# Performance work log

Measured on AMD Instinct MI355X. Metric: run time of the kernel, lower is better.

Reference implementation:

```python
import jax
import jax.numpy as jnp
from jax import lax
import numpy as np

D_MODEL = 1024
BATCH = 8
SEQ = 8192
DEPTH = 2

GLA_HEADS = 4
GLA_DK = 64
GLA_DV = 128
GLA_GATE_RANK = 16
GLA_GATE_TEMP = 16.0
GLA_CHUNK = 64
NSA_HEADS = 8
NSA_KV_GROUPS = 2
NSA_HPG = NSA_HEADS // NSA_KV_GROUPS
NSA_DH = 64
NSA_CMP_BLOCK = 32
NSA_CMP_STRIDE = 16
NSA_CMP_HIDDEN = 128
NSA_SEL_BLOCK = 64
NSA_TOPN = 16
NSA_WINDOW = 512
NSA_QBLOCK = 128
NSA_BRANCHES = 3
SGU_WIDTH = 2 * D_MODEL
SGU_GROUPS = 8
SGU_CHUNK = 128
FFN_HIDDEN = 4 * D_MODEL
NORM_EPS = 1e-6
NEG_BIG = -1e30
POS_BIG = 1e30

EVEN_PROJ_SIZES = (GLA_HEADS * GLA_DK, GLA_HEADS * GLA_DK, GLA_HEADS * GLA_DV, GLA_GATE_RANK, GLA_HEADS * GLA_DV, NSA_HEADS * NSA_DH, NSA_KV_GROUPS * NSA_DH, NSA_KV_GROUPS * NSA_DH, NSA_KV_GROUPS * NSA_DH, NSA_KV_GROUPS * NSA_DH, NSA_KV_GROUPS * NSA_DH, NSA_KV_GROUPS * NSA_DH, NSA_HEADS * NSA_BRANCHES)
EVEN_PROJ_WIDTH = sum(EVEN_PROJ_SIZES)
EVEN_MIX_WIDTH = GLA_HEADS * GLA_DV + NSA_HEADS * NSA_DH


def _rms_norm(x, g):
    xf = x.astype(jnp.float32)
    y = xf * lax.rsqrt(jnp.mean(xf * xf, axis=-1, keepdims=True) + NORM_EPS)
    return (y * g).astype(x.dtype)


def _masked_softmax(s, mask):
    m = mask.astype(jnp.float32)
    s = jnp.where(mask, s, NEG_BIG)
    p = jnp.exp(s - jnp.max(s, axis=-1, keepdims=True)) * m
    return p / jnp.maximum(jnp.sum(p, axis=-1, keepdims=True), 1e-30)


def _squared_relu_mlp(x, w1, w2):
    h = jax.nn.relu(x @ w1)
    return (h * h) @ w2


def _gla(q, k, v, g_lr, r, w_gate, b_gate, norm_g):
    f32 = jnp.float32
    bsz, seq, _ = q.shape
    c = GLA_CHUNK
    nc = seq // c
    glog = jax.nn.log_sigmoid((g_lr @ w_gate + b_gate).astype(f32)) / GLA_GATE_TEMP

    def chunks(t, d):
        return t.astype(f32).reshape(bsz, nc, c, GLA_HEADS, d).transpose(0, 3, 1, 2, 4)

    qc = chunks(q, GLA_DK) * (GLA_DK ** -0.5)
    kc = chunks(k, GLA_DK)
    vc = chunks(v, GLA_DV)
    b = jnp.cumsum(chunks(glog, GLA_DK), axis=3)
    b_last = b[:, :, :, -1:, :]
    q_t = qc * jnp.exp(b)
    k_t = kc * jnp.exp(-b)
    k_end = kc * jnp.exp(b_last - b)
    causal = jnp.tril(jnp.ones((c, c), dtype=bool))
    a = jnp.where(causal, jnp.einsum('bhnid,bhnjd->bhnij', q_t, k_t), 0.0)
    o_intra = jnp.einsum('bhnij,bhnjv->bhniv', a, vc)
    ds = jnp.einsum('bhnjd,bhnjv->bhndv', k_end, vc)
    decay = jnp.exp(b_last[:, :, :, 0, :])

    def step(state, inp):
        dec, d = inp
        return dec[..., None] * state + d, state

    s0 = jnp.zeros((bsz, GLA_HEADS, GLA_DK, GLA_DV), f32)
    _, s_prev = lax.scan(step, s0, (jnp.moveaxis(decay, 2, 0), jnp.moveaxis(ds, 2, 0)))
    s_prev = jnp.moveaxis(s_prev, 0, 2)
    o = o_intra + jnp.einsum('bhnid,bhndv->bhniv', q_t, s_prev)
    o = o.transpose(0, 2, 3, 1, 4).reshape(bsz, seq, GLA_HEADS, GLA_DV)
    o = o * lax.rsqrt(jnp.mean(o * o, axis=-1, keepdims=True) + NORM_EPS) * norm_g
    o = o.reshape(bsz, seq, GLA_HEADS * GLA_DV) * jax.nn.silu(r.astype(f32))
    return o.astype(q.dtype)


def _nsa(q, kc, vc, ks, vs, kw, vw, gate_logits, cmp_pos, cmp_w1, cmp_w2):
    f32 = jnp.float32
    bsz, seq, _ = q.shape
    g_n, hpg, dh, qb_len, w = NSA_KV_GROUPS, NSA_HPG, NSA_DH, NSA_QBLOCK, NSA_WINDOW
    n_qb = seq // qb_len
    n_cmp = (seq - NSA_CMP_BLOCK) // NSA_CMP_STRIDE + 1
    n_sel = seq // NSA_SEL_BLOCK
    topn = min(NSA_TOPN, n_sel)
    scale = dh ** -0.5

    def kv_heads(t):
        return t.reshape(bsz, seq, g_n, dh)

    cmp_idx = jnp.arange(n_cmp)[:, None] * NSA_CMP_STRIDE + jnp.arange(NSA_CMP_BLOCK)[None, :]

    def compress(t, i):
        blocks = kv_heads(t)[:, cmp_idx] + cmp_pos[i][None, None, :, None, :]
        blocks = blocks.transpose(0, 3, 1, 2, 4).reshape(bsz, g_n, n_cmp, NSA_CMP_BLOCK * dh)
        return jax.nn.gelu(blocks @ cmp_w1[i]) @ cmp_w2[i]

    k_cmp = compress(kc, 0)
    v_cmp = compress(vc, 1)
    cmp_start = jnp.arange(n_cmp) * NSA_CMP_STRIDE
    cmp_end = cmp_start + NSA_CMP_BLOCK - 1
    sel_start = jnp.arange(n_sel) * NSA_SEL_BLOCK
    overlap = ((cmp_start[:, None] < sel_start[None, :] + NSA_SEL_BLOCK)
               & (cmp_start[:, None] + NSA_CMP_BLOCK > sel_start[None, :])).astype(f32)

    k_sel = kv_heads(ks).reshape(bsz, n_sel, NSA_SEL_BLOCK, g_n, dh).transpose(0, 3, 1, 2, 4)
    v_sel = kv_heads(vs).reshape(bsz, n_sel, NSA_SEL_BLOCK, g_n, dh).transpose(0, 3, 1, 2, 4)
    pad = ((0, 0), (0, 0), (w, 0), (0, 0))
    k_win = jnp.pad(kv_heads(kw).transpose(0, 2, 1, 3), pad)
    v_win = jnp.pad(kv_heads(vw).transpose(0, 2, 1, 3), pad)

    qb = (q * scale).reshape(bsz, n_qb, qb_len, g_n, hpg, dh).transpose(1, 0, 3, 4, 2, 5)
    gb = jax.nn.sigmoid(gate_logits.astype(f32)).reshape(bsz, n_qb, qb_len, g_n, hpg, NSA_BRANCHES)
    gb = gb.transpose(1, 0, 3, 4, 2, 5)
    b_ix = jnp.arange(bsz)[:, None, None, None]
    g_ix = jnp.arange(g_n)[None, :, None, None]
    within = jnp.arange(NSA_SEL_BLOCK)
    win_off = jnp.arange(qb_len + w)
    sel_j = jnp.arange(n_sel)

    def block(args):
        n, qn, gn = args
        t = n * qb_len + jnp.arange(qb_len)
        s_c = jnp.einsum('bghqd,bgcd->bghqc', qn, k_cmp).astype(f32)
        p_c = _masked_softmax(s_c, cmp_end[None, :] <= t[:, None])
        o_c = jnp.einsum('bghqc,bgcd->bghqd', p_c.astype(v_cmp.dtype), v_cmp)
        imp = jnp.einsum('bgqc,cj->bgqj', jnp.sum(p_c, axis=2), overlap)
        cur = t // NSA_SEL_BLOCK
        forced = (sel_j[None, :] == 0) | (sel_j[None, :] == cur[:, None]) | (sel_j[None, :] == cur[:, None] - 1)
        allowed = sel_start[None, :] <= t[:, None]
        score = jnp.where(forced, POS_BIG, jnp.where(allowed, imp, NEG_BIG))
        top_val, top_idx = lax.top_k(score, topn)
        blk_ok = top_val > 0.5 * NEG_BIG
        k_g = k_sel[b_ix, g_ix, top_idx]
        v_g = v_sel[b_ix, g_ix, top_idx]
        kpos = top_idx[..., None] * NSA_SEL_BLOCK + within
        ok = blk_ok[..., None] & (kpos <= t[None, None, :, None, None])
        s_s = jnp.einsum('bghqd,bgqnkd->bghqnk', qn, k_g).astype(f32)
        s_s = s_s.reshape(bsz, g_n, hpg, qb_len, topn * NSA_SEL_BLOCK)
        p_s = _masked_softmax(s_s, ok.reshape(bsz, g_n, 1, qb_len, topn * NSA_SEL_BLOCK))
        p_s = p_s.reshape(bsz, g_n, hpg, qb_len, topn, NSA_SEL_BLOCK).astype(v_g.dtype)
        o_s = jnp.einsum('bghqnk,bgqnkd->bghqd', p_s, v_g)
        k_w = lax.dynamic_slice_in_dim(k_win, n * qb_len, qb_len + w, axis=2)
        v_w = lax.dynamic_slice_in_dim(v_win, n * qb_len, qb_len + w, axis=2)
        kpos_w = n * qb_len - w + win_off
        ok_w = (kpos_w[None, :] >= 0) & (kpos_w[None, :] <= t[:, None]) & (kpos_w[None, :] > t[:, None] - w)
        s_w = jnp.einsum('bghqd,bgkd->bghqk', qn, k_w).astype(f32)
        p_w = _masked_softmax(s_w, ok_w)
        o_w = jnp.einsum('bghqk,bgkd->bghqd', p_w.astype(v_w.dtype), v_w)
        out = gn[..., 0:1] * o_c + gn[..., 1:2] * o_s + gn[..., 2:3] * o_w
        return out.astype(q.dtype)

    o = lax.map(block, (jnp.arange(n_qb), qb, gb))
    return o.transpose(1, 0, 4, 2, 3, 5).reshape(bsz, seq, NSA_HEADS * dh)


def _even_mixer(x, w_in, w_out, gla_w_gate, gla_b_gate, gla_norm, nsa_gate_b, nsa_cmp_pos, nsa_cmp_w1, nsa_cmp_w2):
    offsets = [int(o) for o in np.cumsum(EVEN_PROJ_SIZES)[:-1]]
    gq, gk, gv, glr, gr, nq, kc, vc, ks, vs, kw, vw, ng = jnp.split(x @ w_in, offsets, axis=-1)
    o_a = _gla(gq, gk, gv, glr, gr, gla_w_gate, gla_b_gate, gla_norm)
    o_b = _nsa(nq, kc, vc, ks, vs, kw, vw, ng + nsa_gate_b, nsa_cmp_pos, nsa_cmp_w1, nsa_cmp_w2)
    return jnp.concatenate([o_a, o_b], axis=-1) @ w_out


def _sgu_mixer(x, w_in, ln_g, ln_b, w_s, b_s, w_out):
    bsz, seq, _ = x.shape
    h = jax.nn.gelu(x @ w_in)
    u, v = jnp.split(h, 2, axis=-1)
    vf = v.astype(jnp.float32)
    mu = jnp.mean(vf, axis=-1, keepdims=True)
    var = jnp.mean((vf - mu) ** 2, axis=-1, keepdims=True)
    v = ((vf - mu) * lax.rsqrt(var + NORM_EPS) * ln_g + ln_b).astype(x.dtype)
    n_ch = seq // SGU_CHUNK
    v = v.reshape(bsz, n_ch, SGU_CHUNK, SGU_GROUPS, SGU_WIDTH // SGU_GROUPS)
    w_causal = jnp.where(jnp.tril(jnp.ones((SGU_CHUNK, SGU_CHUNK), dtype=bool)), w_s, 0.0)
    mixed = jnp.einsum('gts,bnsgc->bntgc', w_causal, v) + b_s.T[:, :, None]
    y = u * mixed.reshape(bsz, seq, SGU_WIDTH)
    return y @ w_out


def setup_inputs(seed: int = 0) -> dict:
    key = jax.random.key(seed)
    k = jax.random.split(key, 20)
    ne = (DEPTH + 1) // 2
    no = DEPTH // 2
    f32 = jnp.float32

    def normal(kk, shape):
        return jax.random.normal(kk, shape, f32)

    def dense(kk, shape, fan_in):
        return normal(kk, shape) * (fan_in ** -0.5)

    return {
        'x': normal(k[0], (BATCH, SEQ, D_MODEL)),
        'norm_g': 1.0 + 0.05 * normal(k[1], (DEPTH, 4, D_MODEL)),
        'ffn_w1': dense(k[2], (DEPTH, D_MODEL, FFN_HIDDEN), D_MODEL),
        'ffn_w2': dense(k[3], (DEPTH, FFN_HIDDEN, D_MODEL), FFN_HIDDEN),
        'e_w_in': dense(k[4], (ne, D_MODEL, EVEN_PROJ_WIDTH), D_MODEL),
        'e_w_out': dense(k[5], (ne, EVEN_MIX_WIDTH, D_MODEL), EVEN_MIX_WIDTH),
        'gla_w_gate': dense(k[6], (ne, GLA_GATE_RANK, GLA_HEADS * GLA_DK), GLA_GATE_RANK),
        'gla_b_gate': 0.1 * normal(k[7], (ne, GLA_HEADS * GLA_DK)),
        'gla_norm': 1.0 + 0.05 * normal(k[8], (ne, GLA_HEADS, GLA_DV)),
        'nsa_gate_b': 0.1 * normal(k[9], (ne, NSA_HEADS * NSA_BRANCHES)),
        'nsa_cmp_pos': 0.1 * normal(k[10], (ne, 2, NSA_CMP_BLOCK, NSA_DH)),
        'nsa_cmp_w1': dense(k[11], (ne, 2, NSA_CMP_BLOCK * NSA_DH, NSA_CMP_HIDDEN), NSA_CMP_BLOCK * NSA_DH),
        'nsa_cmp_w2': dense(k[12], (ne, 2, NSA_CMP_HIDDEN, NSA_DH), NSA_CMP_HIDDEN),
        'o_w_in': dense(k[13], (no, D_MODEL, 2 * SGU_WIDTH), D_MODEL),
        'o_ln_g': 1.0 + 0.05 * normal(k[14], (no, SGU_WIDTH)),
        'o_ln_b': 0.02 * normal(k[15], (no, SGU_WIDTH)),
        'o_w_s': dense(k[16], (no, SGU_GROUPS, SGU_CHUNK, SGU_CHUNK), SGU_CHUNK),
# ... rest of the reference not shown
```

## Files before the change

### kernel.hip

```cpp
#include <hip/hip_runtime.h>
#include <hip/hip_cooperative_groups.h>
#include <cstdio>
namespace cg = cooperative_groups;

#ifndef MEGA
#define MEGA 1
#endif

typedef unsigned short bf16_t;
typedef short bf16x8 __attribute__((ext_vector_type(8)));
typedef short s16x4 __attribute__((ext_vector_type(4)));
typedef float f32x16 __attribute__((ext_vector_type(16)));
typedef float f32v2 __attribute__((ext_vector_type(2)));
typedef __bf16 bf16v2 __attribute__((ext_vector_type(2)));
typedef unsigned u32x4 __attribute__((ext_vector_type(4)));
typedef unsigned u32x2 __attribute__((ext_vector_type(2)));
#define DI __device__ __forceinline__
DI int tid_opaque() { int t = threadIdx.x; asm volatile("" : "+v"(t)); return t; }
#define TIDX tid_opaque()

constexpr int T_TOK = 65536, SEQ = 8192, DM = 1024;
constexpr int PW = 3072;
constexpr int C_GQ = 0, C_GK = 256, C_GV = 512, C_GLR = 1024, C_GR = 1040, C_NQ = 1552, C_KC = 2064, C_VC = 2192,
              C_KS = 2320, C_VS = 2448, C_KW = 2576, C_VW = 2704, C_NG = 2832;
constexpr float EPS = 1e-6f;
constexpr int NTHR = 512, WPB = 8, LDS_BYTES = 131072 + 64;
constexpr size_t MiB = 1024ull * 1024ull;
constexpr size_t W_FFN1_0 = 0, W_FFN1_1 = 8 * MiB, W_FFN2_0 = 16 * MiB, W_FFN2_1 = 24 * MiB, W_EIN = 32 * MiB, W_EOUT = 38 * MiB,
                 W_OIN = 40 * MiB, W_OOUT = 48 * MiB, W_CW1 = 52 * MiB, W_CW2 = 53 * MiB, W_BIAS1 = 53 * MiB + 65536,
                 W_CNT = 53 * MiB + 131072;
constexpr size_t R1 = 64 * MiB, R2 = 576 * MiB, R3 = 704 * MiB, R4 = 832 * MiB, R5 = 960 * MiB;
constexpr size_t R_KCMP = R5, R_VCMPT = R5 + 1 * MiB, R_VST = R5 + 2 * MiB, R_VWT = R5 + 18 * MiB, R_DECAY = R5 + 34 * MiB;

struct Params {
  const float* x; const float* norm_g; const float* ffn_w1; const float* ffn_w2; const float* e_w_in; const float* e_w_out;
  const float* gla_w_gate; const float* gla_b_gate; const float* gla_norm; const float* nsa_gate_b; const float* cmp_pos;
  const float* cmp_w1; const float* cmp_w2; const float* o_w_in; const float* o_ln_g; const float* o_ln_b; const float* o_w_s;
  const float* o_b_s; const float* o_w_out;
  float* out; char* ws;
};

DI int crow(int r, int kb) { return (r & 3) + 8 * (r >> 2) + 4 * kb; }
DI f32x16 mfma(bf16x8 a, bf16x8 b, f32x16 c) { return __builtin_amdgcn_mfma_f32_32x32x16_bf16(a, b, c, 0, 0, 0); }
DI unsigned pk2(float a, float b) { f32v2 v = {a, b}; bf16v2 r = __builtin_convertvector(v, bf16v2); return __builtin_bit_cast(unsigned, r); }
DI bf16_t f2bf(float a) { return (bf16_t)(pk2(a, 0.f) & 0xffffu); }
DI float bf2f(bf16_t u) { return __uint_as_float(((unsigned)u) << 16); }
DI float bflo(unsigned u) { return __uint_as_float(u << 16); }
DI float bfhi(unsigned u) { return __uint_as_float(u & 0xffff0000u); }
DI bf16x8 pack8(float a0, float a1, float a2, float a3, float a4, float a5, float a6, float a7) {
  u32x4 p; p[0] = pk2(a0, a1); p[1] = pk2(a2, a3); p[2] = pk2(a4, a5); p[3] = pk2(a6, a7);
  return __builtin_bit_cast(bf16x8, p);
}
DI bf16x8 ld2x4(const bf16_t* p) {
  s16x4 lo = *(const s16x4*)p; s16x4 hi = *(const s16x4*)(p + 8);
  return __builtin_shufflevector(lo, hi, 0, 1, 2, 3, 4, 5, 6, 7);
}
DI float wave_sum(float v) {
#pragma unroll
  for (int o = 32; o > 0; o >>= 1) v += __shfl_xor(v, o);
  return v;
}
DI f32x16 zero16() { f32x16 z;
#pragma unroll
  for (int i = 0; i < 16; ++i) z[i] = 0.f; return z; }
DI float gelu_tanh(float x) { float u = 1.5957691216f * (x + 0.044715f * x * x * x); return x / (1.f + __expf(-u)); }
DI float sigmoidf_(float x) { return 1.f / (1.f + __expf(-x)); }

DI void conv_weight(const float* __restrict__ src, bf16_t* __restrict__ dst, int K, int N, int Npad) {
  const long total = (long)Npad * (K >> 3);
  const long stride = (long)gridDim.x * blockDim.x;
  for (long i = (long)blockIdx.x * blockDim.x + TIDX; i < total; i += stride) {
    const int n = (int)(i % Npad); const int k8 = (int)(i / Npad);
    float v[8];
#pragma unroll
    for (int j = 0; j < 8; ++j) v[j] = (n < N) ? src[(size_t)(k8 * 8 + j) * N + n] : 0.f;
    u32x4 o; o[0] = pk2(v[0], v[1]); o[1] = pk2(v[2], v[3]); o[2] = pk2(v[4], v[5]); o[3] = pk2(v[6], v[7]);
    *(u32x4*)(dst + (size_t)n * K + k8 * 8) = o;
  }
}

DI void prenorm_rows(const float* __restrict__ x, const float* __restrict__ g, bf16_t* __restrict__ xn) {
  const int lane = TIDX & 63, wave = TIDX >> 6;
  const int nw = gridDim.x * WPB;
  for (int row = blockIdx.x * WPB + wave; row < T_TOK; row += nw) {
    const float4* xr = (const float4*)(x + (size_t)row * DM);
    float4 a[4]; float ss = 0.f;
#pragma unroll
    for (int k = 0; k < 4; ++k) { a[k] = xr[k * 64 + lane]; ss += a[k].x * a[k].x + a[k].y * a[k].y + a[k].z * a[k].z + a[k].w * a[k].w; }
    ss = wave_sum(ss);
    const float rs = rsqrtf(ss * (1.f / DM) + EPS);
#pragma unroll
    for (int k = 0; k < 4; ++k) {
      const float4 gg = ((const float4*)g)[k * 64 + lane];
      u32x2 o; o[0] = pk2(a[k].x * rs * gg.x, a[k].y * rs * gg.y); o[1] = pk2(a[k].z * rs * gg.z, a[k].w * rs * gg.w);
      *(u32x2*)(xn + (size_t)row * DM + k * 256 + lane * 4) = o;
    }
  }
}

template <bool HIN_F32, bool HOUT_F32>
DI void resnorm_rows(const bf16_t* __restrict__ m, const float* __restrict__ hin_f, const bf16_t* hin_b, float* __restrict__ hout_f,
                     bf16_t* hout_b, const float* __restrict__ gpost, const float* __restrict__ gnext, bf16_t* __restrict__ xn) {
  const int lane = TIDX & 63, wave = TIDX >> 6;
  const int nw = gridDim.x * WPB;
  for (int row = blockIdx.x * WPB + wave; row < T_TOK; row += nw) {
    float mv[16]; float ss = 0.f;
#pragma unroll
    for (int k = 0; k < 4; ++k) {
      const u32x2 u = *(const u32x2*)(m + (size_t)row * DM + k * 256 + lane * 4);
      mv[k * 4 + 0] = bflo(u[0]); mv[k * 4 + 1] = bfhi(u[0]); mv[k * 4 + 2] = bflo(u[1]); mv[k * 4 + 3] = bfhi(u[1]);
    }
    float hv[16];
#pragma unroll
    for (int k = 0; k < 4; ++k) {
      if (HIN_F32) {
        const float4 h4 = ((const float4*)(hin_f + (size_t)row * DM))[k * 64 + lane];
        hv[k * 4 + 0] = h4.x; hv[k * 4 + 1] = h4.y; hv[k * 4 + 2] = h4.z; hv[k * 4 + 3] = h4.w;
      } else {
        const u32x2 u = *(const u32x2*)(hin_b + (size_t)row * DM + k * 256 + lane * 4);
        hv[k * 4 + 0] = bflo(u[0]); hv[k * 4 + 1] = bfhi(u[0]); hv[k * 4 + 2] = bflo(u[1]); hv[k * 4 + 3] = bfhi(u[1]);
      }
    }
#pragma unroll
    for (int i = 0; i < 16; ++i) ss += mv[i] * mv[i];
    ss = wave_sum(ss);
    const float rs = rsqrtf(ss * (1.f / DM) + EPS);
    float s2 = 0.f;
#pragma unroll
    for (int k = 0; k < 4; ++k) {
      const float4 gg = ((const float4*)gpost)[k * 64 + lane];
      hv[k * 4 + 0] += mv[k * 4 + 0] * rs * gg.x; hv[k * 4 + 1] += mv[k * 4 + 1] * rs * gg.y;
      hv[k * 4 + 2] += mv[k * 4 + 2] * rs * gg.z; hv[k * 4 + 3] += mv[k * 4 + 3] * rs * gg.w;
      if (HOUT_F32) {
        float4 o; o.x = hv[k * 4 + 0]; o.y = hv[k * 4 + 1]; o.z = hv[k * 4 + 2]; o.w = hv[k * 4 + 3];
        ((float4*)(hout_f + (size_t)row * DM))[k * 64 + lane] = o;
      } else {
        u32x2 o; o[0] = pk2(hv[k * 4 + 0], hv[k * 4 + 1]); o[1] = pk2(hv[k * 4 + 2], hv[k * 4 + 3]);
        *(u32x2*)(hout_b + (size_t)row * DM + k * 256 + lane * 4) = o;
      }
    }
    if (xn) {
#pragma unroll
      for (int i = 0; i < 16; ++i) s2 += hv[i] * hv[i];
      s2 = wave_sum(s2);
      const float r2 = rsqrtf(s2 * (1.f / DM) + EPS);
#pragma unroll
      for (int k = 0; k < 4; ++k) {
        const float4 gg = ((const float4*)gnext)[k * 64 + lane];
        u32x2 o; o[0] = pk2(hv[k * 4 + 0] * r2 * gg.x, hv[k * 4 + 1] * r2 * gg.y); o[1] = pk2(hv[k * 4 + 2] * r2 * gg.z, hv[k * 4 + 3] * r2 * gg.w);
        *(u32x2*)(xn + (size_t)row * DM + k * 256 + lane * 4) = o;
      }
    }
  }
}

DI void phase_prep(const Params& P) {
  char* ws = P.ws;
  conv_weight(P.ffn_w1, (bf16_t*)(ws + W_FFN1_0), 1024, 4096, 4096);
  conv_weight(P.ffn_w1 + (size_t)1024 * 4096, (bf16_t*)(ws + W_FFN1_1), 1024, 4096, 4096);
// ... 470 lines not shown
    for (int j = 0; j < 4; ++j) o[j] = (unsigned)v[2 * j] | ((unsigned)v[2 * j + 1] << 16);
    bf16_t* dst = (bf16_t*)(P.ws + (which ? R_VWT : R_VST)) + ((size_t)(b * 2 + g) * 64 + dh) * SEQ + t8 * 8;
    *(u32x4*)dst = o;
  }
}

DI f32x16 qk_tile(const bf16_t* krow, const bf16x8 (&qf)[4]) {
  f32x16 s = zero16();
#pragma unroll
  for (int i = 0; i < 4; ++i) { const bf16x8 kf = *(const bf16x8*)(krow + i * 16); s = mfma(kf, qf[i], s); }
  return s;
}

DI float half_max(float x) {
  const auto r = __builtin_amdgcn_permlane32_swap(__float_as_uint(x), __float_as_uint(x), false, false);
  return fmaxf(__uint_as_float(r[0]), __uint_as_float(r[1]));
}
DI float half_sum(float x) {
  const auto r = __builtin_amdgcn_permlane32_swap(__float_as_uint(x), __float_as_uint(x), false, false);
  return __uint_as_float(r[0]) + __uint_as_float(r[1]);
}
DI s16x4 lds_tr(const char* p) { return __builtin_amdgcn_ds_read_tr16_b64_v4i16((__attribute__((address_space(3))) s16x4*)p); }

template <bool EDGE>
DI void softmax_tile(f32x16& s, int k0, int tq, int lo, bool bit, int kb, f32x16& o0, f32x16& o1, float& m, float& l) {
  constexpr float CS = 0.125f * 1.4426950408889634f;
  float tmax = -1e30f;
  if (EDGE) {
#pragma unroll
    for (int r = 0; r < 16; ++r) {
      const int key = k0 + crow(r, kb);
      const bool vd = (key <= tq) && (key > lo);
      s[r] = vd ? s[r] * CS : -1e30f;
      tmax = fmaxf(tmax, s[r]);
    }
  } else {
#pragma unroll
    for (int r = 0; r < 16; ++r) tmax = fmaxf(tmax, s[r]);
    tmax *= CS;
  }
  tmax = bit ? tmax : -1e30f;
  tmax = half_max(tmax);
  if (__ballot(tmax > m) != 0ull) {
    const float mn = fmaxf(m, tmax);
    const float alpha = __builtin_amdgcn_exp2f(m - mn);
    l *= alpha; m = mn;
#pragma unroll
    for (int r = 0; r < 16; ++r) { o0[r] *= alpha; o1[r] *= alpha; }
  }
  const bool live = bit && (m > -5e29f);
  float ps = 0.f;
#pragma unroll
  for (int r = 0; r < 16; ++r) {
    const float e = EDGE ? __builtin_amdgcn_exp2f(s[r] - m) : __builtin_amdgcn_exp2f(__builtin_fmaf(s[r], CS, -m));
    s[r] = live ? e : 0.f;
    ps += s[r];
  }
  l += ps;
}

struct HeadAcc { f32x16 o0, o1; float m, l; };

template <bool EDGE>
DI void attn_step2(const bf16_t* sKt, const char* sVt, const bf16x8 (&qa)[4], const bf16x8 (&qb)[4], int k0, int tq, int lo, bool bit,
                   int lane, HeadAcc& A, HeadAcc& B) {
  const int l32 = lane & 31, kb = lane >> 5, i16 = lane & 15, q = i16 >> 2, p = i16 & 3, gc = (lane >> 4) & 1;
  f32x16 sa = zero16(), sb = zero16();
#pragma unroll
  for (int i = 0; i < 4; ++i) {
    const bf16x8 kf = *(const bf16x8*)(sKt + l32 * 72 + i * 16 + kb * 8);
    sa = mfma(kf, qa[i], sa); sb = mfma(kf, qb[i], sb);
  }
  bf16x8 vf[2][2];
#pragma unroll
  for (int dt = 0; dt < 2; ++dt)
#pragma unroll
    for (int sI = 0; sI < 2; ++sI) {
      const char* vp = sVt + (16 * sI + 4 * kb + q) * 144 + (dt * 32 + gc * 16 + 4 * p) * 2;
      const s16x4 lo4 = lds_tr(vp), hi4 = lds_tr(vp + 8 * 144);
      vf[dt][sI] = __builtin_shufflevector(lo4, hi4, 0, 1, 2, 3, 4, 5, 6, 7);
    }
  softmax_tile<EDGE>(sa, k0, tq, lo, bit, kb, A.o0, A.o1, A.m, A.l);
  softmax_tile<EDGE>(sb, k0, tq, lo, bit, kb, B.o0, B.o1, B.m, B.l);
#pragma unroll
  for (int sI = 0; sI < 2; ++sI) {
    const bf16x8 pa = pack8(sa[8 * sI], sa[8 * sI + 1], sa[8 * sI + 2], sa[8 * sI + 3], sa[8 * sI + 4], sa[8 * sI + 5], sa[8 * sI + 6], sa[8 * sI + 7]);
    const bf16x8 pb = pack8(sb[8 * sI], sb[8 * sI + 1], sb[8 * sI + 2], sb[8 * sI + 3], sb[8 * sI + 4], sb[8 * sI + 5], sb[8 * sI + 6], sb[8 * sI + 7]);
    A.o0 = mfma(vf[0][sI], pa, A.o0); A.o1 = mfma(vf[1][sI], pa, A.o1);
    B.o0 = mfma(vf[0][sI], pb, B.o0); B.o1 = mfma(vf[1][sI], pb, B.o1);
  }
}

template <bool WIN>
DI void nsa_branch2(const bf16_t* kbase, const bf16_t* vbase, char* smem, int st0, int st1, int qt, int tq, const bf16x8 (&qa)[4],
                    const bf16x8 (&qb)[4], unsigned mk0, unsigned mk1, unsigned mk2, unsigned mk3, HeadAcc& A, HeadAcc& B) {
  const int tid = TIDX, lane = tid & 63;
  const int srow = tid >> 3, schunk = (tid & 7) * 8;
  const bf16_t* kg = kbase + (size_t)srow * PW + schunk;
  const bf16_t* vg = vbase + (size_t)srow * PW + schunk;
  const int soff = (srow * 72 + schunk) * 2;
  u32x4 rk = *(const u32x4*)(kg + (size_t)st0 * 64 * PW), rv = *(const u32x4*)(vg + (size_t)st0 * 64 * PW);
  *(u32x4*)(smem + soff) = rk; *(u32x4*)(smem + 9216 + soff) = rv;
  __syncthreads();
  for (int st = st0; st <= st1; ++st) {
    const int cur = (st - st0) & 1;
    if (st < st1) { rk = *(const u32x4*)(kg + (size_t)(st + 1) * 64 * PW); rv = *(const u32x4*)(vg + (size_t)(st + 1) * 64 * PW); }
    const bf16_t* bK = (const bf16_t*)(smem + cur * 18432);
    const char* bV = smem + cur * 18432 + 9216;
    bool bit = true;
    if (!WIN) { const unsigned mw = st < 32 ? mk0 : (st < 64 ? mk1 : (st < 96 ? mk2 : mk3)); bit = (mw >> (st & 31)) & 1u; }
    const bool any = WIN ? true : (__ballot(bit) != 0ull);
#pragma unroll
    for (int tt = 0; tt < 2; ++tt) {
      const int kt = 2 * st + tt;
      const bool in_range = WIN ? (kt <= qt && kt >= qt - 16) : (kt <= qt);
      if (in_range && any) {
        const bool edge = WIN ? (kt == qt || kt == qt - 16) : (kt == qt);
        if (edge) attn_step2<true>(bK + tt * 32 * 72, bV + tt * 32 * 144, qa, qb, kt * 32, tq, WIN ? tq - 512 : -1, bit, lane, A, B);
        else attn_step2<false>(bK + tt * 32 * 72, bV + tt * 32 * 144, qa, qb, kt * 32, tq, WIN ? tq - 512 : -1, bit, lane, A, B);
      }
    }
    if (st < st1) { *(u32x4*)(smem + (cur ^ 1) * 18432 + soff) = rk; *(u32x4*)(smem + (cur ^ 1) * 18432 + 9216 + soff) = rv; }
    __syncthreads();
  }
}

DI void fold_partial(bf16_t* dst, float f, const f32x16& a0, const f32x16& a1, int kb) {
#pragma unroll
  for (int gq = 0; gq < 4; ++gq) {
    bf16_t* d0 = dst + 8 * gq + 4 * kb;
    bf16_t* d1 = d0 + 32;
    const u32x2 p0 = *(const u32x2*)d0, p1 = *(const u32x2*)d1;
    u32x2 u0, u1;
    u0[0] = pk2(bflo(p0[0]) + f * a0[gq * 4], bfhi(p0[0]) + f * a0[gq * 4 + 1]);
    u0[1] = pk2(bflo(p0[1]) + f * a0[gq * 4 + 2], bfhi(p0[1]) + f * a0[gq * 4 + 3]);
    u1[0] = pk2(bflo(p1[0]) + f * a1[gq * 4], bfhi(p1[0]) + f * a1[gq * 4 + 1]);
    u1[1] = pk2(bflo(p1[1]) + f * a1[gq * 4 + 2], bfhi(p1[1]) + f * a1[gq * 4 + 3]);
    *(u32x2*)d0 = u0; *(u32x2*)d1 = u1;
  }
}

DI void nsa_block(const Params& P, int b, int g, int qb, char* smem) {
  const int wv = __builtin_amdgcn_readfirstlane(TIDX >> 6);
  const int qt = qb * 8 + wv;
  float* imp = (float*)smem + wv * 4096;
  const bf16_t* proj = (const bf16_t*)(P.ws + R1);
  bf16_t* mix = (bf16_t*)(P.ws + R3);
  const int lane = TIDX & 63, l32 = lane & 31, kb = lane >> 5;
  const int t0 = qt * 32, tq = t0 + l32;
  const size_t tokq = (size_t)b * SEQ + tq;
  const bf16_t* qrow = proj + tokq * PW;
  const bf16_t* kcmp = (const bf16_t*)(P.ws + R_KCMP) + (size_t)(b * 2 + g) * 512 * 64;
  const bf16_t* vcmpT = (const bf16_t*)(P.ws + R_VCMPT) + (size_t)(b * 2 + g) * 64 * 512;
  for (int i = lane; i < 4096; i += 64) imp[i] = 0.f;
  const int nct = (qt >> 4) + 1;
  for (int hh = 0; hh < 4; ++hh) {
    const int head = g * 4 + hh;
    bf16x8 qf[4];
#pragma unroll
    for (int i = 0; i < 4; ++i) qf[i] = *(const bf16x8*)(qrow + C_NQ + head * 64 + i * 16 + kb * 8);
    float m = -1e30f, l = 0.f;
    for (int ct = 0; ct < nct; ++ct) {
      f32x16 s = qk_tile(kcmp + (size_t)(ct * 32 + l32) * 64 + kb * 8, qf);
      float tmax = -1e30f;
#pragma unroll
      for (int r = 0; r < 16; ++r) {
        const int c = ct * 32 + crow(r, kb);
        const bool vd = (c * 16 + 31 <= tq);
        s[r] = vd ? s[r] * 0.125f : -1e30f;
        tmax = fmaxf(tmax, s[r]);
      }
      const float mn = fmaxf(m, tmax);
      float ps = 0.f;
#pragma unroll
      for (int r = 0; r < 16; ++r) ps += (s[r] > -5e29f) ? __expf(s[r] - mn) : 0.f;
      l = l * __expf(m - mn) + ps; m = mn;
    }
    const float mo = __shfl_xor(m, 32), lo_ = __shfl_xor(l, 32);
    const float M = fmaxf(m, mo);
    const float L = l * __expf(m - M) + lo_ * __expf(mo - M);
    const float invL = 1.f / fmaxf(L, 1e-30f);
    f32x16 o0 = zero16(), o1 = zero16();
    float carry = 0.f;
    for (int ct = 0; ct < nct; ++ct) {
      f32x16 s = qk_tile(kcmp + (size_t)(ct * 32 + l32) * 64 + kb * 8, qf);
#pragma unroll
      for (int r = 0; r < 16; ++r) {
        const int c = ct * 32 + crow(r, kb);
        const bool vd = (c * 16 + 31 <= tq);
        s[r] = vd ? __expf(s[r] * 0.125f - M) * invL : 0.f;
      }
      float y[4];
#pragma unroll
      for (int gi = 0; gi < 4; ++gi) y[gi] = __shfl_xor(s[4 * gi + 3], 32);
#pragma unroll
      for (int gi = 0; gi < 4; ++gi) {
        const float s4 = (s[4 * gi] + s[4 * gi + 1]) + (s[4 * gi + 2] + s[4 * gi + 3]);
        const float extra = kb ? y[gi] : (gi == 0 ? carry : y[gi > 0 ? gi - 1 : 0]);
        const int j = ct * 8 + 2 * gi + kb;
        imp[j * 32 + l32] += s4 + extra;
      }
      carry = y[3];
#pragma unroll
      for (int sI = 0; sI < 2; ++sI) {
        const bf16x8 pf = pack8(s[8 * sI], s[8 * sI + 1], s[8 * sI + 2], s[8 * sI + 3], s[8 * sI + 4], s[8 * sI + 5], s[8 * sI + 6], s[8 * sI + 7]);
        const bf16x8 va = ld2x4(vcmpT + (size_t)(l32)*512 + ct * 32 + 16 * sI + 4 * kb);
        const bf16x8 vb = ld2x4(vcmpT + (size_t)(32 + l32) * 512 + ct * 32 + 16 * sI + 4 * kb);
        o0 = mfma(va, pf, o0); o1 = mfma(vb, pf, o1);
      }
    }
    const float g0 = sigmoidf_(bf2f(qrow[C_NG + head * 3 + 0]) + P.nsa_gate_b[head * 3 + 0]);
#pragma unroll
    for (int gq = 0; gq < 4; ++gq) {
      u32x2 u0, u1;
      u0[0] = pk2(g0 * o0[gq * 4], g0 * o0[gq * 4 + 1]); u0[1] = pk2(g0 * o0[gq * 4 + 2], g0 * o0[gq * 4 + 3]);
      u1[0] = pk2(g0 * o1[gq * 4], g0 * o1[gq * 4 + 1]); u1[1] = pk2(g0 * o1[gq * 4 + 2], g0 * o1[gq * 4 + 3]);
      *(u32x2*)(mix + tokq * DM + 512 + head * 64 + 8 * gq + 4 * kb) = u0;
      *(u32x2*)(mix + tokq * DM + 512 + head * 64 + 32 + 8 * gq + 4 * kb) = u1;
    }
  }
  asm volatile("s_waitcnt lgkmcnt(0)" ::: "memory");
  __builtin_amdgcn_wave_barrier();
  unsigned mk0 = 0, mk1 = 0, mk2 = 0, mk3 = 0;
  for (int q = 0; q < 32; ++q) {
    const int tqq = t0 + q, cur = tqq >> 6;
    const float v0 = imp[lane * 32 + q], v1 = imp[(lane + 64) * 32 + q];
    const int j0 = lane, j1 = lane + 64;
    const float s0 = (j0 == 0 || j0 == cur || j0 == cur - 1) ? 1e30f : (j0 <= cur ? v0 : -1e30f);
    const float s1 = (j1 == cur || j1 == cur - 1) ? 1e30f : (j1 <= cur ? v1 : -1e30f);
    int c0 = 0, c1 = 0;
#pragma unroll
    for (int k = 0; k < 64; ++k) {
      const float a0 = __int_as_float(__builtin_amdgcn_readlane(__float_as_int(s0), k));
      const float a1 = __int_as_float(__builtin_amdgcn_readlane(__float_as_int(s1), k));
      c0 += ((a0 > s0) || (a0 == s0 && k < lane)) ? 1 : 0;
      c0 += (a1 > s0) ? 1 : 0;
      c1 += (a0 >= s1) ? 1 : 0;
      c1 += ((a1 > s1) || (a1 == s1 && k < lane)) ? 1 : 0;
    }
    const bool sel0 = (s0 > -5e29f) && (c0 < 16);
    const bool sel1 = (s1 > -5e29f) && (c1 < 16);
    const unsigned long long blo = __ballot(sel0), bhi = __ballot(sel1);
    if (l32 == q) { mk0 = (unsigned)blo; mk1 = (unsigned)(blo >> 32); mk2 = (unsigned)bhi; mk3 = (unsigned)(bhi >> 32); }
  }
  asm volatile("" ::: "memory");
  __syncthreads();
  const bf16_t* ksel = proj + (size_t)b * SEQ * PW + C_KS + g * 64;
  const bf16_t* vsel = proj + (size_t)b * SEQ * PW + C_VS + g * 64;
  const bf16_t* kwin = proj + (size_t)b * SEQ * PW + C_KW + g * 64;
  const bf16_t* vwin = proj + (size_t)b * SEQ * PW + C_VW + g * 64;
  const int st1 = 4 * qb + 3, wst0 = qb > 2 ? 4 * qb - 8 : 0;
#pragma unroll 1
  for (int hp = 0; hp < 2; ++hp) {
    const int head = g * 4 + hp * 2;
    bf16x8 qa[4], qb_[4];
#pragma unroll
    for (int i = 0; i < 4; ++i) {
      qa[i] = *(const bf16x8*)(qrow + C_NQ + head * 64 + i * 16 + kb * 8);
      qb_[i] = *(const bf16x8*)(qrow + C_NQ + (head + 1) * 64 + i * 16 + kb * 8);
    }
    bf16_t* dstA = mix + tokq * DM + 512 + head * 64;
    bf16_t* dstB = dstA + 64;
    HeadAcc A, B;
    A.o0 = zero16(); A.o1 = zero16(); A.m = -1e30f; A.l = 0.f; B.o0 = zero16(); B.o1 = zero16(); B.m = -1e30f; B.l = 0.f;
    nsa_branch2<false>(ksel, vsel, smem, 0, st1, qt, tq, qa, qb_, mk0, mk1, mk2, mk3, A, B);
    {
      const float gA = sigmoidf_(bf2f(qrow[C_NG + head * 3 + 1]) + P.nsa_gate_b[head * 3 + 1]);
      const float gB = sigmoidf_(bf2f(qrow[C_NG + (head + 1) * 3 + 1]) + P.nsa_gate_b[(head + 1) * 3 + 1]);
      fold_partial(dstA, gA / fmaxf(half_sum(A.l), 1e-30f), A.o0, A.o1, kb);
      fold_partial(dstB, gB / fmaxf(half_sum(B.l), 1e-30f), B.o0, B.o1, kb);
    }
    A.o0 = zero16(); A.o1 = zero16(); A.m = -1e30f; A.l = 0.f; B.o0 = zero16(); B.o1 = zero16(); B.m = -1e30f; B.l = 0.f;
    nsa_branch2<true>(kwin, vwin, smem, wst0, st1, qt, tq, qa, qb_, 0u, 0u, 0u, 0u, A, B);
    {
      const float gA = sigmoidf_(bf2f(qrow[C_NG + head * 3 + 2]) + P.nsa_gate_b[head * 3 + 2]);
      const float gB = sigmoidf_(bf2f(qrow[C_NG + (head + 1) * 3 + 2]) + P.nsa_gate_b[(head + 1) * 3 + 2]);
      fold_partial(dstA, gA / fmaxf(half_sum(A.l), 1e-30f), A.o0, A.o1, kb);
      fold_partial(dstB, gB / fmaxf(half_sum(B.l), 1e-30f), B.o0, B.o1, kb);
    }
  }
}

DI void sgu_item(const Params& P, int item, char* smem) {
  const bf16_t* H = (const bf16_t*)(P.ws + R1);
  bf16_t* Y = (bf16_t*)P.out;
  float* smu = (float*)smem; float* srs = smu + 128; float* sc1 = srs + 128; float* srw = sc1 + 128;
  bf16_t* sW = (bf16_t*)(smem + 2048);
  char* sV = smem + 2048 + 34816;
  const int tid = TIDX, lane = tid & 63, wave = __builtin_amdgcn_readfirstlane(tid >> 6), l32 = lane & 31, kb = lane >> 5;
  const size_t tok0 = (size_t)item * 128;
#pragma unroll 1
  for (int tb = 0; tb < 16; tb += 4) {
    u32x4 uu[4][4];
#pragma unroll
    for (int a = 0; a < 4; ++a)
#pragma unroll
      for (int k = 0; k < 4; ++k) uu[a][k] = *(const u32x4*)(H + (tok0 + wave * 16 + tb + a) * 4096 + 2048 + k * 512 + lane * 8);
#pragma unroll
    for (int a = 0; a < 4; ++a) {
      float sm = 0.f, s2 = 0.f;
#pragma unroll
      for (int k = 0; k < 4; ++k)
#pragma unroll
        for (int e = 0; e < 4; ++e) { const float x0 = bflo(uu[a][k][e]), x1 = bfhi(uu[a][k][e]); sm += x0 + x1; s2 += x0 * x0 + x1 * x1; }
      sm = wave_sum(sm); s2 = wave_sum(s2);
      const float mu = sm * (1.f / 2048.f);
      const float var = fmaxf(s2 * (1.f / 2048.f) - mu * mu, 0.f);
      if (lane == 0) { smu[wave * 16 + tb + a] = mu; srs[wave * 16 + tb + a] = rsqrtf(var + EPS); }
    }
  }
  __syncthreads();
  const int srow = tid >> 5, schunk = tid & 31;
#pragma unroll 1
  for (int g = 0; g < 8; ++g) {
    u32x4 vreg[8], ureg[8];
#pragma unroll
    for (int i = 0; i < 8; ++i) {
      const bf16_t* hp = H + (tok0 + srow + 16 * i) * 4096 + g * 256 + schunk * 8;
      vreg[i] = *(const u32x4*)(hp + 2048);
      ureg[i] = *(const u32x4*)hp;
    }
    {
      const int t = tid >> 2, qr = tid & 3;
      const float* wrow = P.o_w_s + ((size_t)g * 128 + t) * 128 + qr * 32;
      float c1 = 0.f, rw = 0.f;
#pragma unroll 1
      for (int c8 = 0; c8 < 4; ++c8) {
        const float4 f0 = *(const float4*)(wrow + c8 * 8), f1 = *(const float4*)(wrow + c8 * 8 + 4);
        float wv[8] = {f0.x, f0.y, f0.z, f0.w, f1.x, f1.y, f1.z, f1.w};
        float ov[8];
#pragma unroll
        for (int e = 0; e < 8; ++e) {
          const int sx = qr * 32 + c8 * 8 + e;
          const float w = (sx <= t) ? wv[e] : 0.f;
          rw += w;
          const float wp = bf2f(f2bf(w * srs[sx]));
          c1 += wp * smu[sx];
          ov[e] = wp;
        }
        u32x4 o; o[0] = pk2(ov[0], ov[1]); o[1] = pk2(ov[2], ov[3]); o[2] = pk2(ov[4], ov[5]); o[3] = pk2(ov[6], ov[7]);
        *(u32x4*)(sW + t * 136 + qr * 32 + c8 * 8) = o;
      }
      c1 += __shfl_xor(c1, 1); rw += __shfl_xor(rw, 1);
      c1 += __shfl_xor(c1, 2); rw += __shfl_xor(rw, 2);
      if (qr == 0) { sc1[t] = c1; srw[t] = rw; }
    }
#pragma unroll
    for (int i = 0; i < 8; ++i) *(u32x4*)(sV + (srow + 16 * i) * 544 + schunk * 16) = vreg[i];
    __syncthreads();
    const int tt = wave & 3, chh = wave >> 2;
    f32x16 acc[4];
#pragma unroll
    for (int c = 0; c < 4; ++c) acc[c] = zero16();
    {
      const int i16 = lane & 15, q = i16 >> 2, p = i16 & 3, gc = (lane >> 4) & 1;
      const char* vb = sV + (8 * kb + q) * 544 + (chh * 128 + gc * 16 + 4 * p) * 2;
      const bf16_t* wb = sW + (tt * 32 + l32) * 136 + kb * 8;
      const int nks = 2 * (tt + 1);
      for (int ks = 0; ks < nks; ++ks) {
        const bf16x8 wf = *(const bf16x8*)(wb + ks * 16);
#pragma unroll
        for (int c = 0; c < 4; ++c) {
          const s16x4 lo = lds_tr(vb + ks * 16 * 544 + c * 64);
          const s16x4 hi = lds_tr(vb + (ks * 16 + 4) * 544 + c * 64);
          const bf16x8 vf = __builtin_shufflevector(lo, hi, 0, 1, 2, 3, 4, 5, 6, 7);
          acc[c] = mfma(vf, wf, acc[c]);
        }
      }
    }
    __syncthreads();
    {
      const int t = tt * 32 + l32;
      const float c1 = sc1[t], rw = srw[t], bs = P.o_b_s[g * 128 + t];
#pragma unroll
      for (int c = 0; c < 4; ++c)
#pragma unroll
        for (int gq = 0; gq < 4; ++gq) {
          const int chl = (chh * 4 + c) * 32 + 8 * gq + 4 * kb;
          const float4 lg = *(const float4*)(P.o_ln_g + g * 256 + chl), lb = *(const float4*)(P.o_ln_b + g * 256 + chl);
          const float m0 = lg.x * (acc[c][gq * 4 + 0] - c1) + lb.x * rw + bs;
          const float m1 = lg.y * (acc[c][gq * 4 + 1] - c1) + lb.y * rw + bs;
          const float m2 = lg.z * (acc[c][gq * 4 + 2] - c1) + lb.z * rw + bs;
          const float m3 = lg.w * (acc[c][gq * 4 + 3] - c1) + lb.w * rw + bs;
          u32x2 o; o[0] = pk2(m0, m1); o[1] = pk2(m2, m3);
          *(u32x2*)(sV + t * 520 + chl * 2) = o;
        }
    }
    __syncthreads();
#pragma unroll
    for (int i = 0; i < 8; ++i) {
      const char* mp = sV + (srow + 16 * i) * 520 + schunk * 16;
      const u32x2 ma = *(const u32x2*)mp, mb = *(const u32x2*)(mp + 8);
      const u32x4 uu = ureg[i];
      u32x4 o;
      o[0] = pk2(bflo(uu[0]) * bflo(ma[0]), bfhi(uu[0]) * bfhi(ma[0]));
      o[1] = pk2(bflo(uu[1]) * bflo(ma[1]), bfhi(uu[1]) * bfhi(ma[1]));
      o[2] = pk2(bflo(uu[2]) * bflo(mb[0]), bfhi(uu[2]) * bfhi(mb[0]));
      o[3] = pk2(bflo(uu[3]) * bflo(mb[1]), bfhi(uu[3]) * bfhi(mb[1]));
      *(u32x4*)(Y + (tok0 + srow + 16 * i) * 2048 + g * 256 + schunk * 8) = o;
    }
    __syncthreads();
  }
}

constexpr int NPHASE = 17;
DI void run_phase(const Params& P, int ph, char* smem) {
  char* ws = P.ws;
  bf16_t* r1 = (bf16_t*)(ws + R1); bf16_t* r2 = (bf16_t*)(ws + R2); bf16_t* r3 = (bf16_t*)(ws + R3); bf16_t* r4 = (bf16_t*)(ws + R4);
  unsigned* cnt = (unsigned*)(ws + W_CNT);
  const int lane = TIDX & 63, wave = TIDX >> 6, half = TIDX >> 8;
  char* hsmem = smem + half * 65536;
  switch (ph) {
    case 0: phase_prep(P); break;
    case 1: gemm_run<0>(r2, (const bf16_t*)(ws + W_EIN), PW, 1024, r1, PW, smem); break;
    case 2: {
      if (blockIdx.x < 64) nsa_compress_task(P, blockIdx.x * WPB + wave);
      volatile int* s_item = (volatile int*)(smem + LDS_BYTES - 16);
      for (;;) {
        __syncthreads();
        if (TIDX == 0) *s_item = (int)atomicAdd(cnt + 0, 1u);
        __syncthreads();
        const int pair = *s_item;
        if (pair >= 2048) break;
        gla_p1_item(P, pair * 2 + half, hsmem);
      }
    } break;
    case 3: gla_scan(P);
    case 30: {
      volatile int* s_item = (volatile int*)(smem + 131072);
      for (;;) {
        __syncthreads();
        if (TIDX == 0) *s_item = (int)atomicAdd(cnt + 1, 1u);
        __syncthreads();
        const int it = *s_item;
        if (it >= 512) break;
        nsa_block(P, (it & 15) >> 1, it & 1, 31 - (it >> 4), smem);
      }
    } break;
    case 4:
      for (int item = blockIdx.x * 2 + half; item < 4096; item += gridDim.x * 2) gla_p3_item(P, item, hsmem);
      break;
    case 5: gemm_run<0>(r3, (const bf16_t*)(ws + W_EOUT), 1024, 1024, r4, 1024, smem); break;
    case 6: resnorm_rows<true, false>(r4, P.x, nullptr, nullptr, r3, P.norm_g + 1 * 1024, P.norm_g + 2 * 1024, r2); break;
    case 7: gemm_run<1>(r2, (const bf16_t*)(ws + W_FFN1_0), 4096, 1024, r1, 4096, smem); break;
    case 8: gemm_run<0>(r1, (const bf16_t*)(ws + W_FFN2_0), 1024, 4096, r4, 1024, smem); break;
    case 9: resnorm_rows<false, false>(r4, nullptr, r3, nullptr, r3, P.norm_g + 3 * 1024, P.norm_g + 4 * 1024, r2); break;
    case 10: gemm_run<2>(r2, (const bf16_t*)(ws + W_OIN), 4096, 1024, r1, 4096, smem); break;
    case 11:
      for (int item = blockIdx.x; item < 512; item += gridDim.x) sgu_item(P, item, smem);
      break;
    case 12: gemm_run<0>((const bf16_t*)P.out, (const bf16_t*)(ws + W_OOUT), 1024, 2048, r4, 1024, smem); break;
    case 13: resnorm_rows<false, false>(r4, nullptr, r3, nullptr, r3, P.norm_g + 5 * 1024, P.norm_g + 6 * 1024, r2); break;
    case 14: gemm_run<1>(r2, (const bf16_t*)(ws + W_FFN1_1), 4096, 1024, r1, 4096, smem); break;
    case 15: gemm_run<0>(r1, (const bf16_t*)(ws + W_FFN2_1), 1024, 4096, r4, 1024, smem); break;
    case 16: resnorm_rows<false, true>(r4, nullptr, r3, P.out, nullptr, P.norm_g + 7 * 1024, nullptr, nullptr); break;
    default: break;
  }
}

#if !MEGA
extern __shared__ __attribute__((aligned(16))) unsigned char lds_dyn[];
__global__ void __launch_bounds__(NTHR, 2) k_phase(Params P, int ph) {
  char* smem = (char*)lds_dyn;
  run_phase(P, ph, smem);
}
#endif

#if MEGA
extern __shared__ __attribute__((aligned(16))) unsigned char lds_dyn[];
__global__ void __launch_bounds__(NTHR, 2) k_mega(Params P) {
  char* smem = (char*)lds_dyn;
  cg::grid_group grid = cg::this_grid();
#ifndef PROBE
#define PROBE 0
#endif
#define GEMM_PH(n) run_phase(P, n, smem); grid.sync(); if (PROBE == 1) { run_phase(P, n, smem); grid.sync(); }
  run_phase(P, 0, smem); grid.sync();
  if (PROBE == 3) { run_phase(P, 0, smem); grid.sync(); }
  GEMM_PH(1)
  run_phase(P, 2, smem); grid.sync();
  if (PROBE == 4) { if (blockIdx.x == 0 && TIDX == 0) ((unsigned*)(P.ws + W_CNT))[0] = 0u; grid.sync(); run_phase(P, 2, smem); grid.sync(); }
  run_phase(P, 3, smem); grid.sync();
  if (PROBE == 2) {
    if (blockIdx.x == 0 && TIDX == 0) ((unsigned*)(P.ws + W_CNT))[1] = 0u;
    grid.sync();
    run_phase(P, 30, smem); grid.sync();
  }
  run_phase(P, 4, smem); grid.sync();
  if (PROBE == 5) { run_phase(P, 4, smem); grid.sync(); }
  GEMM_PH(5)
  run_phase(P, 6, smem); grid.sync();
  if (PROBE == 6) { run_phase(P, 6, smem); grid.sync(); run_phase(P, 6, smem); grid.sync(); run_phase(P, 6, smem); grid.sync(); }
  GEMM_PH(7)
  GEMM_PH(8)
  run_phase(P, 9, smem); grid.sync();
  GEMM_PH(10)
  run_phase(P, 11, smem); grid.sync();
  if (PROBE == 7) { run_phase(P, 11, smem); grid.sync(); }
  GEMM_PH(12)
  run_phase(P, 13, smem); grid.sync();
  GEMM_PH(14)
  GEMM_PH(15)
  run_phase(P, 16, smem);
}
#endif

extern "C" void kernel_launch(void* const* d_in, const int* in_sizes, int n_in, void* d_out, int out_size, void* d_ws, size_t ws_size,
                              hipStream_t stream) {
  Params p{};
  p.x = (const float*)d_in[0]; p.norm_g = (const float*)d_in[1]; p.ffn_w1 = (const float*)d_in[2]; p.ffn_w2 = (const float*)d_in[3];
  p.e_w_in = (const float*)d_in[4]; p.e_w_out = (const float*)d_in[5]; p.gla_w_gate = (const float*)d_in[6]; p.gla_b_gate = (const float*)d_in[7];
  p.gla_norm = (const float*)d_in[8]; p.nsa_gate_b = (const float*)d_in[9]; p.cmp_pos = (const float*)d_in[10]; p.cmp_w1 = (const float*)d_in[11];
  p.cmp_w2 = (const float*)d_in[12]; p.o_w_in = (const float*)d_in[13]; p.o_ln_g = (const float*)d_in[14]; p.o_ln_b = (const float*)d_in[15];
  p.o_w_s = (const float*)d_in[16]; p.o_b_s = (const float*)d_in[17]; p.o_w_out = (const float*)d_in[18];
  p.out = (float*)d_out; p.ws = (char*)d_ws;
  if (ws_size < 1024ull * MiB) { fprintf(stderr, "workspace too small: %zu\n", ws_size); return; }
  static int grid_blocks = 0;
  if (!grid_blocks) {
    int dev = 0, cus = 0, per_cu = 0;
    (void)hipGetDevice(&dev);
    (void)hipDeviceGetAttribute(&cus, hipDeviceAttributeMultiprocessorCount, dev);
#if MEGA
    if (hipFuncSetAttribute((const void*)k_mega, hipFuncAttributeMaxDynamicSharedMemorySize, LDS_BYTES) != hipSuccess) fprintf(stderr, "hipFuncSetAttribute failed\n");
    (void)hipOccupancyMaxActiveBlocksPerMultiprocessor(&per_cu, (const void*)k_mega, NTHR, LDS_BYTES);
#else
    if (hipFuncSetAttribute((const void*)k_phase, hipFuncAttributeMaxDynamicSharedMemorySize, LDS_BYTES) != hipSuccess) fprintf(stderr, "hipFuncSetAttribute failed\n");
    (void)hipOccupancyMaxActiveBlocksPerMultiprocessor(&per_cu, (const void*)k_phase, NTHR, LDS_BYTES);
#endif
    if (per_cu < 1) fprintf(stderr, "occupancy query returned %d\n", per_cu);
    grid_blocks = cus;
  }
#if MEGA
  void* args[] = {&p};
  hipError_t e = hipLaunchCooperativeKernel((void*)k_mega, dim3(grid_blocks), dim3(NTHR), args, LDS_BYTES, stream);
  if (e != hipSuccess) fprintf(stderr, "cooperative launch failed: %s (grid %d)\n", hipGetErrorString(e), grid_blocks);
#else
  for (int ph = 0; ph < NPHASE; ++ph) k_phase<<<grid_blocks, NTHR, LDS_BYTES, stream>>>(p, ph);
#endif
}
```

Before: 6.295 ms.

## Replace pairwise-rank top-k block selection with per-query radix threshold search

NSA top-k block selection used to rank 128 candidate blocks per query by pairwise readlane comparisons, looping over 32 queries per wave. Now each lane pair owns one query, holds 64 candidates in registers as order-preserving integer keys, and finds the 16th-largest threshold with a 32-step bitwise radix search. Partial counts are combined across the two half-waves with permlane32_swap. Ties are broken by index so the output masks match the old ones. This removes the O(32*64*64) readlane/compare work per wave, at the cost of 64 key registers per lane, which may raise register pressure.

```diff
diff --git a/kernel.hip b/kernel.hip
--- a/kernel.hip
+++ b/kernel.hip
@@ -5,6 +5,9 @@
 
 #ifndef MEGA
 #define MEGA 1
+#endif
+#ifndef PROBE
+#define PROBE 0
 #endif
 
 typedef unsigned short bf16_t;
@@ -781,8 +784,9 @@
   const bf16_t* qrow = proj + tokq * PW;
   const bf16_t* kcmp = (const bf16_t*)(P.ws + R_KCMP) + (size_t)(b * 2 + g) * 512 * 64;
   const bf16_t* vcmpT = (const bf16_t*)(P.ws + R_VCMPT) + (size_t)(b * 2 + g) * 64 * 512;
+  const int nct = (qt >> 4) + 1;
+  {
   for (int i = lane; i < 4096; i += 64) imp[i] = 0.f;
-  const int nct = (qt >> 4) + 1;
   for (int hh = 0; hh < 4; ++hh) {
     const int head = g * 4 + hh;
     bf16x8 qf[4];
@@ -850,27 +854,48 @@
   }
   asm volatile("s_waitcnt lgkmcnt(0)" ::: "memory");
   __builtin_amdgcn_wave_barrier();
+  }
   unsigned mk0 = 0, mk1 = 0, mk2 = 0, mk3 = 0;
-  for (int q = 0; q < 32; ++q) {
-    const int tqq = t0 + q, cur = tqq >> 6;
-    const float v0 = imp[lane * 32 + q], v1 = imp[(lane + 64) * 32 + q];
-    const int j0 = lane, j1 = lane + 64;
-    const float s0 = (j0 == 0 || j0 == cur || j0 == cur - 1) ? 1e30f : (j0 <= cur ? v0 : -1e30f);
-    const float s1 = (j1 == cur || j1 == cur - 1) ? 1e30f : (j1 <= cur ? v1 : -1e30f);
-    int c0 = 0, c1 = 0;
-#pragma unroll
-    for (int k = 0; k < 64; ++k) {
-      const float a0 = __int_as_float(__builtin_amdgcn_readlane(__float_as_int(s0), k));
-      const float a1 = __int_as_float(__builtin_amdgcn_readlane(__float_as_int(s1), k));
-      c0 += ((a0 > s0) || (a0 == s0 && k < lane)) ? 1 : 0;
-      c0 += (a1 > s0) ? 1 : 0;
-      c1 += (a0 >= s1) ? 1 : 0;
-      c1 += ((a1 > s1) || (a1 == s1 && k < lane)) ? 1 : 0;
-    }
-    const bool sel0 = (s0 > -5e29f) && (c0 < 16);
-    const bool sel1 = (s1 > -5e29f) && (c1 < 16);
-    const unsigned long long blo = __ballot(sel0), bhi = __ballot(sel1);
-    if (l32 == q) { mk0 = (unsigned)blo; mk1 = (unsigned)(blo >> 32); mk2 = (unsigned)bhi; mk3 = (unsigned)(bhi >> 32); }
+  {
+    const int cur = tq >> 6, jb = kb * 64;
+    unsigned key[64];
+#pragma unroll
+    for (int i = 0; i < 64; ++i) {
+      const int j = jb + i;
+      const float v = imp[j * 32 + l32];
+      const bool forced = (j == 0) || (j == cur) || (j == cur - 1);
+      key[i] = forced ? 0xffffffffu : (j <= cur ? __float_as_uint(v) + 1u : 0u);
+    }
+    unsigned T = 0u;
+#pragma unroll 1
+    for (int bit = 31; bit >= 0; --bit) {
+      const unsigned Tc = T | (1u << bit);
+      int cnt = 0;
+#pragma unroll
+      for (int i = 0; i < 64; ++i) cnt += (key[i] >= Tc) ? 1 : 0;
+      const auto r = __builtin_amdgcn_permlane32_swap((unsigned)cnt, (unsigned)cnt, false, false);
+      cnt = (int)(r[0] + r[1]);
+      T = (cnt >= 16) ? Tc : T;
+    }
+    int cgt = 0, ceq = 0;
+#pragma unroll
+    for (int i = 0; i < 64; ++i) { cgt += (key[i] > T) ? 1 : 0; ceq += (key[i] == T) ? 1 : 0; }
+    const auto rg = __builtin_amdgcn_permlane32_swap((unsigned)cgt, (unsigned)cgt, false, false);
+    const int need = 16 - (int)(rg[0] + rg[1]);
+    const auto re = __builtin_amdgcn_permlane32_swap((unsigned)ceq, (unsigned)ceq, false, false);
+    int running = kb ? (int)(re[0] + re[1]) - ceq : 0;
+    unsigned mlo = 0u, mhi = 0u;
+#pragma unroll
+    for (int i = 0; i < 64; ++i) {
+      const bool eq = key[i] == T;
+      const bool sl = (key[i] != 0u) && ((key[i] > T) || (eq && running < need));
+      running += eq ? 1 : 0;
+      if (i < 32) mlo |= sl ? (1u << i) : 0u; else mhi |= sl ? (1u << (i - 32)) : 0u;
+    }
+    const auto rl = __builtin_amdgcn_permlane32_swap(mlo, mlo, false, false);
+    const auto rh = __builtin_amdgcn_permlane32_swap(mhi, mhi, false, false);
+    const unsigned olo = rl[0] ^ rl[1] ^ mlo, ohi = rh[0] ^ rh[1] ^ mhi;
+    mk0 = kb ? olo : mlo; mk1 = kb ? ohi : mhi; mk2 = kb ? mlo : olo; mk3 = kb ? mhi : ohi;
   }
   asm volatile("" ::: "memory");
   __syncthreads();
@@ -1100,9 +1125,6 @@
 __global__ void __launch_bounds__(NTHR, 2) k_mega(Params P) {
   char* smem = (char*)lds_dyn;
   cg::grid_group grid = cg::this_grid();
-#ifndef PROBE
-#define PROBE 0
-#endif
 #define GEMM_PH(n) run_phase(P, n, smem); grid.sync(); if (PROBE == 1) { run_phase(P, n, smem); grid.sync(); }
   run_phase(P, 0, smem); grid.sync();
   if (PROBE == 3) { run_phase(P, 0, smem); grid.sync(); }
```

Result: no change. 6.191 ms (-1.7%).
